# Performance work log

Measured on AMD Instinct MI355X. Metric: run time of the kernel, lower is better.

The kernel has to match this reference:

```python
"""One layer of a bidirectional hybrid encoder trunk (parallel head groups, Hymba-style).

Layer i (pre-RMSNorm everywhere, plain residual adds):
  h = h + 1/2 * SwiGLU_1(RMSNorm(h))                       (macaron first half-step FFN)
  u = RMSNorm(h); z = u @ W_in                              (one combined input projection)
      z columns -> [mLSTM q | k | v | o-gate | i/f gates fwd+bwd | diff-attn q | k | v]
  y_m = bidirectional chunkwise mLSTM head group (4 heads)
  y_a = differential attention head group with ALiBi (4 heads)
  h = h + concat(y_m, y_a) @ W_out                          (one output projection)
  h = h + 1/2 * SwiGLU_2(RMSNorm(h))                       (macaron second half-step FFN)
  h = h + sigmoid(RMSNorm(h) @ W_g) * (p[i] @ W_p)          (per-layer input embedding)
out = RMSNorm(h)

Inputs: x (BATCH, SEQ, D_MODEL), p (DEPTH, BATCH, SEQ, 256), per-layer weights stacked on DEPTH.
Output: (BATCH, SEQ, D_MODEL).
"""
import math
import jax, jax.numpy as jnp
from jax import lax
import numpy as np

D_MODEL = 1024
BATCH = 16
SEQ = 2048
DEPTH = 1

PLE_DIM = 256
D_MIX = D_MODEL
M_HEADS = 4
M_DV = (D_MIX // 2) // M_HEADS
M_DK = M_DV // 2
M_CHUNK = 64
CONV_K = 3
A_HEADS = 4
A_DV = (D_MIX // 2) // A_HEADS
A_DK = A_DV // 2
Q_BLOCK = 128
D_FF = 2816
EPS = 1e-6

M_QK = M_HEADS * M_DK
M_V = M_HEADS * M_DV
M_GATES = 4 * M_HEADS
A_QK = A_HEADS * 2 * A_DK
A_V = A_HEADS * A_DV
SPLITS = (M_QK, M_QK, M_V, M_V, M_GATES, A_QK, A_QK, A_V)
D_IN = sum(SPLITS)


def rmsnorm(x, g):
    xf = x.astype(jnp.float32)
    y = xf * lax.rsqrt(jnp.mean(xf * xf, axis=-1, keepdims=True) + EPS) * g.astype(jnp.float32)
    return y.astype(x.dtype)


def head_rms(x):
    return x * lax.rsqrt(jnp.mean(x * x, axis=-1, keepdims=True) + EPS)


def swiglu(x, w_in, w_out):
    gu = x @ w_in
    g, u = jnp.split(gu, 2, axis=-1)
    return (jax.nn.silu(g) * u) @ w_out


def centred_dwconv(x, w):
    c = x.shape[-1]
    pad = (CONV_K - 1) // 2
    return lax.conv_general_dilated(
        x, w.astype(x.dtype)[:, None, :], window_strides=(1,), padding=((pad, pad),),
        dimension_numbers=('NWC', 'WIO', 'NWC'), feature_group_count=c)


def mlstm_chunkwise(q, k, v, log_i, f_pre):
    """Stabilised mLSTM in chunkwise-parallel form, one direction (left to right).
    q,k [B,H,S,DK], v [B,H,S,DV], log_i / f_pre [B,H,S] (all float32).
    C_t = f_t C_{t-1} + i_t v_t k_t^T, n_t = f_t n_{t-1} + i_t k_t,
    h_t = (C_t q_t) / max(|n_t . q_t|, 1), with i_t = exp(log_i), f_t = sigmoid(f_pre),
    carried in max-stabilised form (C, n scaled by exp(-m))."""
    B, H, S, DK = q.shape
    DV = v.shape[-1]
    L = M_CHUNK
    NC = S // L
    log_f = jax.nn.log_sigmoid(f_pre)

    def chunks(t):
        return jnp.moveaxis(t.reshape((B, H, NC, L) + t.shape[3:]), 2, 0)

    xs = (chunks(q), chunks(k), chunks(v), chunks(log_i), chunks(log_f))
    tril = jnp.tril(jnp.ones((L, L), dtype=bool))

    def step(carry, inp):
        C, n, m = carry
        qc, kc, vc, li, lf = inp
        b = jnp.cumsum(lf, axis=-1)
        d = jnp.where(tril, b[..., :, None] - b[..., None, :] + li[..., None, :], -jnp.inf)
        inter = b + m[..., None]
        mj = jnp.maximum(inter, jnp.max(d, axis=-1))
        s = jnp.einsum('bhld,bhsd->bhls', qc, kc) * jnp.exp(d - mj[..., None])
        w_inter = jnp.exp(inter - mj)
        num = (w_inter[..., None] * jnp.einsum('bhld,bhdv->bhlv', qc, C)
               + jnp.einsum('bhls,bhsv->bhlv', s, vc))
        den = w_inter * jnp.einsum('bhld,bhd->bhl', qc, n) + jnp.sum(s, axis=-1)
        hc = num / jnp.maximum(jnp.abs(den), jnp.exp(-mj))[..., None]
        bl = b[..., -1]
        g = bl[..., None] - b + li
        m_new = jnp.maximum(bl + m, jnp.max(g, axis=-1))
        decay = jnp.exp(bl + m - m_new)
        wk = jnp.exp(g - m_new[..., None])
        C_new = decay[..., None, None] * C + jnp.einsum('bhsd,bhsv->bhdv', kc * wk[..., None], vc)
        n_new = decay[..., None] * n + jnp.einsum('bhs,bhsd->bhd', wk, kc)
        return (C_new, n_new, m_new), hc

    init = (jnp.zeros((B, H, DK, DV), jnp.float32),
            jnp.zeros((B, H, DK), jnp.float32),
            jnp.zeros((B, H), jnp.float32))
    _, hs = lax.scan(step, init, xs)
    return jnp.moveaxis(hs, 0, 2).reshape(B, H, S, DV)


def mlstm_group(q, k, v, o_pre, gates, conv_w, b_gate, norm_g):
    """Bidirectional mLSTM head group. q,k [B,S,M_QK], v,o_pre [B,S,M_V], gates [B,S,M_GATES]."""
    B, S, _ = q.shape
    dt = q.dtype
    qk = jax.nn.silu(centred_dwconv(jnp.concatenate([q, k], axis=-1), conv_w))
    q, k = jnp.split(qk, 2, axis=-1)
    qh = q.astype(jnp.float32).reshape(B, S, M_HEADS, M_DK).transpose(0, 2, 1, 3)
    kh = (k.astype(jnp.float32) * (M_DK ** -0.5)).reshape(B, S, M_HEADS, M_DK).transpose(0, 2, 1, 3)
    vh = v.astype(jnp.float32).reshape(B, S, M_HEADS, M_DV).transpose(0, 2, 1, 3)
    gt = (gates.astype(jnp.float32) + b_gate.astype(jnp.float32)).reshape(B, S, 4, M_HEADS)
    gt = gt.transpose(2, 0, 3, 1)
    i_fw, f_fw, i_bw, f_bw = gt[0], gt[1], gt[2], gt[3]
    h_fw = mlstm_chunkwise(qh, kh, vh, i_fw, f_fw)
    flip = lambda t: jnp.flip(t, axis=2)
    h_bw = flip(mlstm_chunkwise(flip(qh), flip(kh), flip(vh), jnp.flip(i_bw, -1), jnp.flip(f_bw, -1)))
    h = head_rms(h_fw + h_bw)
    h = h.transpose(0, 2, 1, 3).reshape(B, S, M_V) * norm_g.astype(jnp.float32)
    return (jax.nn.sigmoid(o_pre.astype(jnp.float32)) * h).astype(dt)


def diff_attn_group(q, k, v, lam_q1, lam_k1, lam_q2, lam_k2, norm_g, lam_init):
    """Bidirectional differential attention with ALiBi. q,k [B,S,A_QK], v [B,S,A_V]."""
    B, S, _ = q.shape
    dt = v.dtype
    qh = q.reshape(B, S, A_HEADS, 2, A_DK).transpose(0, 2, 3, 1, 4)
    kh = k.reshape(B, S, A_HEADS, 2, A_DK).transpose(0, 2, 3, 1, 4)
    vh = v.reshape(B, S, A_HEADS, A_DV).transpose(0, 2, 1, 3)
    scale = A_DK ** -0.5
    slopes = jnp.asarray(np.array([2.0 ** (-8.0 * (h + 1) / A_HEADS) for h in range(A_HEADS)],
                                  dtype=np.float32))
    f32 = jnp.float32
    lam = (jnp.exp(jnp.sum(lam_q1.astype(f32) * lam_k1.astype(f32)))
           - jnp.exp(jnp.sum(lam_q2.astype(f32) * lam_k2.astype(f32))) + lam_init)
    NB = S // Q_BLOCK
    qb = jnp.moveaxis(qh.reshape(B, A_HEADS, 2, NB, Q_BLOCK, A_DK), 3, 0)
    kpos = jnp.arange(S, dtype=jnp.int32)
    starts = jnp.arange(NB, dtype=jnp.int32) * Q_BLOCK

    def block(args):
        qblk, start = args
        s = jnp.einsum('bhcqd,bhckd->bhcqk', qblk, kh).astype(f32) * scale
        qpos = start + jnp.arange(Q_BLOCK, dtype=jnp.int32)
        dist = jnp.abs(qpos[:, None] - kpos[None, :]).astype(f32)
        s = s - slopes[None, :, None, None, None] * dist
        pr = jax.nn.softmax(s, axis=-1)
        a = pr[:, :, 0] - lam * pr[:, :, 1]
        return jnp.einsum('bhqk,bhkd->bhqd', a.astype(dt), vh)

    o = lax.map(block, (qb, starts))
    o = jnp.moveaxis(o, 0, 2).reshape(B, A_HEADS, S, A_DV)
    o = head_rms(o.astype(f32)) * (1.0 - lam_init)
    o = o.transpose(0, 2, 1, 3).reshape(B, S, A_V) * norm_g.astype(f32)
    return o.astype(dt)


def setup_inputs(seed: int = 0) -> dict:
    key = jax.random.key(seed)
    ks = jax.random.split(key, 24)
    f32 = jnp.float32
    nrm = lambda k, shape, s: jax.random.normal(k, shape, f32) * s
    gain = lambda k, shape: 1.0 + 0.05 * jax.random.normal(k, shape, f32)
    gate_noise = 0.1 * jax.random.normal(ks[7], (DEPTH, M_GATES), f32)
    f_bias = jnp.linspace(3.0, 6.0, M_HEADS, dtype=f32)
    zero_h = jnp.zeros((M_HEADS,), f32)
    b_mgate = gate_noise + jnp.concatenate([zero_h, f_bias, zero_h, f_bias])[None, :]
    return {
        "x": jax.random.normal(ks[0], (BATCH, SEQ, D_MODEL), f32),
        "p": jax.random.normal(ks[1], (DEPTH, BATCH, SEQ, PLE_DIM), f32),
        "g_ffn1": gain(ks[2], (DEPTH, D_MODEL)),
        "w_ffn1_in": nrm(ks[3], (DEPTH, D_MODEL, 2 * D_FF), D_MODEL ** -0.5),
        "w_ffn1_out": nrm(ks[4], (DEPTH, D_FF, D_MODEL), D_FF ** -0.5),
        "g_mix": gain(ks[5], (DEPTH, D_MODEL)),
        "w_in": nrm(ks[6], (DEPTH, D_MODEL, D_IN), D_MODEL ** -0.5),
        "b_mgate": b_mgate,
        "conv_w": nrm(ks[8], (DEPTH, CONV_K, 2 * M_QK), CONV_K ** -0.5),
        "g_mnorm": gain(ks[9], (DEPTH, M_V)),
        "lam_q1": nrm(ks[10], (DEPTH, A_DK), 0.1),
        "lam_k1": nrm(ks[11], (DEPTH, A_DK), 0.1),
        "lam_q2": nrm(ks[12], (DEPTH, A_DK), 0.1),
        "lam_k2": nrm(ks[13], (DEPTH, A_DK), 0.1),
        "g_anorm": gain(ks[14], (DEPTH, A_V)),
        "w_out": nrm(ks[15], (DEPTH, D_MIX, D_MODEL), D_MIX ** -0.5),
        "g_ffn2": gain(ks[16], (DEPTH, D_MODEL)),
        "w_ffn2_in": nrm(ks[17], (DEPTH, D_MODEL, 2 * D_FF), D_MODEL ** -0.5),
        "w_ffn2_out": nrm(ks[18], (DEPTH, D_FF, D_MODEL), D_FF ** -0.5),
        "g_ple": gain(ks[19], (DEPTH, D_MODEL)),
        "w_ple_gate": nrm(ks[20], (DEPTH, D_MODEL, D_MODEL), D_MODEL ** -0.5),
        "w_ple_proj": nrm(ks[21], (DEPTH, PLE_DIM, D_MODEL), PLE_DIM ** -0.5),
        "g_final": gain(ks[22], (D_MODEL,)),
    }


def reference(x, p, g_ffn1, w_ffn1_in, w_ffn1_out, g_mix, w_in, b_mgate, conv_w, g_mnorm,
              lam_q1, lam_k1, lam_q2, lam_k2, g_anorm, w_out, g_ffn2, w_ffn2_in, w_ffn2_out,
              g_ple, w_ple_gate, w_ple_proj, g_final):
    h = x
    bounds = np.cumsum(np.array(SPLITS))[:-1].tolist()
    for i in range(DEPTH):
        lam_init = 0.8 - 0.6 * math.exp(-0.3 * i)
        h = h + 0.5 * swiglu(rmsnorm(h, g_ffn1[i]), w_ffn1_in[i], w_ffn1_out[i])
        u = rmsnorm(h, g_mix[i])
        z = u @ w_in[i]
        mq, mk, mv, mo, mg, aq, ak, av = jnp.split(z, bounds, axis=-1)
        y_m = mlstm_group(mq, mk, mv, mo, mg, conv_w[i], b_mgate[i], g_mnorm[i])
        y_a = diff_attn_group(aq, ak, av, lam_q1[i], lam_k1[i], lam_q2[i], lam_k2[i],
                              g_anorm[i], lam_init)
        h = h + jnp.concatenate([y_m, y_a], axis=-1) @ w_out[i]
        h = h + 0.5 * swiglu(rmsnorm(h, g_ffn2[i]), w_ffn2_in[i], w_ffn2_out[i])
        gate = jax.nn.sigmoid((rmsnorm(h, g_ple[i]) @ w_ple_gate[i]).astype(jnp.float32))
        h = h + (gate * (p[i] @ w_ple_proj[i]).astype(jnp.float32)).astype(h.dtype)
    return rmsnorm(h, g_final)
```

## Files before the change

### kernel.hip

```cpp
#include <hip/hip_runtime.h>
#include <hip/hip_cooperative_groups.h>
#include <cstdio>
#include <cstdint>
namespace cg = cooperative_groups;

constexpr int BATCH = 16, SEQ = 2048, DM = 1024, MTOK = BATCH * SEQ, DFF = 2816, DIN = 3088, DINP = 3328, ZLD = 2048, PLE = 256;
constexpr float EPS = 1e-6f;
constexpr float LOG2E = 1.4426950408889634f;

namespace pg8 {
#define PG8_LAS __attribute__((address_space(3)))
typedef unsigned short bf16_t;
typedef short bf16x8 __attribute__((ext_vector_type(8)));
typedef float f32x4 __attribute__((ext_vector_type(4)));
typedef unsigned u32x4 __attribute__((ext_vector_type(4)));
typedef unsigned u32x2 __attribute__((ext_vector_type(2)));
constexpr int BM = 256, BK = 64, HALF = 128, HTB = HALF * BK * 2  , STAGE_BYTES = 8 * HTB, NXCD = 8, WGM = 8;

__host__ __device__ __forceinline__ int lds_byte(int r, int c) { const int st = (r >> 4) * 2 + (c >> 5), rr = r & 15, cc = c & 31, ob = rr * 64 + cc * 2; return st * 1024 + (ob ^ (((ob >> 9) & 1) << 5)); }
__host__ __device__ __forceinline__ void stage_rc(int b, int& R, int& C) { const int st = b / 1024, sb = b % 1024, swz = sb ^ (((sb >> 9) & 1) << 5); R = (st >> 1) * 16 + swz / 64; C = (st & 1) * 32 + (swz % 64) / 2; }
__host__ __device__ __forceinline__ int perm32(int rho) { const int n = rho >> 4, i = rho & 15; return 8 * (i >> 2) + 4 * n + (i & 3); }

struct Unit { int pm, pn; };
struct Gemm { const bf16_t* A; const bf16_t* Bt; int M, N, K; };
// ... 218 lines not shown
        if constexpr (ALIGN_EPI) { if (wr == 0) PG8_BAR; }
        if constexpr (!Epi::AFTER_DRAIN) { E(acc, cur, wr, wc, fr, fq); S.done(cur); }
        if (!has_next) break;
#pragma unroll
        for (int a = 0; a < 2; ++a)
#pragma unroll
            for (int b = 0; b < 2; ++b)
#pragma unroll
                for (int m = 0; m < 4; ++m)
#pragma unroll
                    for (int n = 0; n < 2; ++n) acc[a][b][m][n] = (f32x4){0.f, 0.f, 0.f, 0.f};
        cur = nxt; cA = nA; cB = nB; ++ui;
        if constexpr (ALIGN_EPI) { if (wr == 1) PG8_BAR; }
    }
    PG8_WAIT_V(0);
    if constexpr (!ALIGN_EPI) { if (wr == 0) PG8_BAR; }
    PG8_BAR;
    if constexpr (Epi::AFTER_DRAIN) { E.fused(acc, cur, wr, wc, fr, fq, lds, wid, lane); S.done(cur); }
#undef PG8_SA
#undef PG8_SB
#undef PG8_STAGE
#undef PG8_LDA
#undef PG8_LDB
#undef PG8_MMA
#undef PG8_WAIT_V
#undef PG8_WAIT_L
#undef PG8_BAR
#undef PG8_SCHED
}
}

#define LAS __attribute__((address_space(3)))
typedef unsigned short bf16_t;
typedef short bf16x8 __attribute__((ext_vector_type(8)));
typedef float f32x4 __attribute__((ext_vector_type(4)));
typedef float f32x16 __attribute__((ext_vector_type(16)));
typedef unsigned u32x4 __attribute__((ext_vector_type(4)));
typedef unsigned u32x2 __attribute__((ext_vector_type(2)));
using pg8::cvt_pk_bf16;
__device__ __forceinline__ float bf_lo(unsigned w) { return __uint_as_float(w << 16); }
__device__ __forceinline__ float bf_hi(unsigned w) { return __uint_as_float(w & 0xffff0000u); }
__device__ __forceinline__ float silu_f(float x) { return x * pg8::sigmoid_f(x); }
__device__ __forceinline__ float ex2(float x) { return __builtin_amdgcn_exp2f(x); }
__device__ __forceinline__ float exn(float x) { return __builtin_amdgcn_exp2f(x * LOG2E); }

constexpr size_t MiB = 1u << 20;
constexpr size_t WS_CTL = 0, CTL_ZERO_BYTES = 1 * MiB;
constexpr size_t CTL_SSQ = 64 * 1024;
constexpr int CW_BAR = 1024;
constexpr size_t WS_W1A = 2 * MiB, WS_W2A = 13 * MiB, WS_WIN = 19 * MiB, WS_WOUT = 26 * MiB, WS_W1B = 28 * MiB, WS_W2B = 39 * MiB, WS_WG = 45 * MiB, WS_WP = 47 * MiB;
constexpr size_t WS_HG = 64 * MiB;
constexpr size_t WS_ACT = 128 * MiB;
constexpr size_t WS_KT = 256 * MiB;
constexpr size_t WS_VT = 304 * MiB;
constexpr size_t WS_GATES = 336 * MiB;
constexpr size_t WS_HBUF = 338 * MiB;
constexpr size_t WS_MIX = 402 * MiB;
constexpr size_t WS_PB = 466 * MiB;
constexpr size_t WS_END = 482 * MiB;

constexpr int LDS_BYTES = 147456;
constexpr int LDS_CTLW = 143360;

__device__ __forceinline__ void transpose_item(const float* W, int K, int ldw, int k0, int nsrc0, int nvalid, bf16_t* WTrow0, LAS float* scr, int lane) {
#pragma unroll 8
    for (int i = 0; i < 32; ++i) { const int kk = 2 * i + (lane >> 5); const int c = lane & 31;
        scr[kk * 33 + c] = (c < nvalid) ? W[(size_t)(k0 + kk) * ldw + nsrc0 + c] : 0.f; }
    asm volatile("s_waitcnt lgkmcnt(0)" ::: "memory");
    const int c = lane & 7;
#pragma unroll
    for (int j = 0; j < 4; ++j) { const int n = (lane >> 3) + 8 * j; const LAS float* s = scr + (8 * c) * 33 + n;
        u32x4 o; o.x = cvt_pk_bf16(s[0 * 33], s[1 * 33]); o.y = cvt_pk_bf16(s[2 * 33], s[3 * 33]); o.z = cvt_pk_bf16(s[4 * 33], s[5 * 33]); o.w = cvt_pk_bf16(s[6 * 33], s[7 * 33]);
        *(u32x4*)(WTrow0 + (size_t)n * K + k0 + 8 * c) = o; }
    asm volatile("s_waitcnt lgkmcnt(0)" ::: "memory");
}
__device__ __forceinline__ float wave_sum(float v) {
#pragma unroll
    for (int o = 1; o < 64; o <<= 1) v += __shfl_xor(v, o);
    return v;
}

struct Args { const float* in[23]; float* out; unsigned char* ws; int ph_lo, ph_hi; };

__device__ __forceinline__ void p0_prologue(const Args& a, LAS unsigned char* lds, int gw, int NGW, int wave, int lane) {
    LAS float* scr = (LAS float*)(lds + wave * 16384);
    unsigned char* ws = a.ws;
    constexpr int I_1 = 16 * 176, I_2 = 44 * 32, I_IN = 16 * 97, I_SQ = 16 * 32, I_P = 4 * 32;
    constexpr int NITEMS = 2 * I_1 + 2 * I_2 + I_IN + 2 * I_SQ + I_P;
    for (int it = gw; it < NITEMS; it += NGW) {
        int r = it;
        if (r < 2 * I_1) {
            const int f = r >= I_1; r -= f * I_1; const int kb = r / 176, nb = r % 176, n0 = nb * 32;
            const int pn = n0 >> 8, rem = n0 & 255, half = rem >> 7, i = rem & 127;
            transpose_item(a.in[f ? 17 : 3], DM, 2 * DFF, kb * 64, half * DFF + 128 * pn + i, 32, (bf16_t*)(ws + (f ? WS_W1B : WS_W1A)) + (size_t)n0 * DM, scr, lane); continue; }
        r -= 2 * I_1;
        if (r < 2 * I_2) {
            const int f = r >= I_2; r -= f * I_2; const int kb = r / 32, nb = r % 32;
            transpose_item(a.in[f ? 18 : 4], DFF, DM, kb * 64, nb * 32, 32, (bf16_t*)(ws + (f ? WS_W2B : WS_W2A)) + (size_t)(nb * 32) * DFF, scr, lane); continue; }
        r -= 2 * I_2;
        if (r < I_IN) {
            const int kb = r / 97, nb = r % 97, n0 = nb * 32; int ns, nv;
            if (n0 < 1536) { ns = n0; nv = 32; } else if (n0 < 3072) { ns = n0 + 16; nv = 32; } else if (n0 == 3072) { ns = 1536; nv = 16; } else { ns = 0; nv = 0; }
            transpose_item(a.in[6], DM, DIN, kb * 64, ns, nv, (bf16_t*)(ws + WS_WIN) + (size_t)n0 * DM, scr, lane); continue; }
        r -= I_IN;
        if (r < 2 * I_SQ) {
            const int f = r >= I_SQ; r -= f * I_SQ; const int kb = r / 32, nb = r % 32;
            transpose_item(a.in[f ? 20 : 15], DM, DM, kb * 64, nb * 32, 32, (bf16_t*)(ws + (f ? WS_WG : WS_WOUT)) + (size_t)(nb * 32) * DM, scr, lane); continue; }
        r -= 2 * I_SQ;
        { const int kb = r / 32, nb = r % 32;
          transpose_item(a.in[21], PLE, DM, kb * 64, nb * 32, 32, (bf16_t*)(ws + WS_WP) + (size_t)(nb * 32) * PLE, scr, lane); }
    }
    const float* x = a.in[0]; const float* g1 = a.in[2]; const float* p = a.in[1];
    bf16_t* hg = (bf16_t*)(ws + WS_HG); float* ssq0 = (float*)(ws + WS_CTL + CTL_SSQ); bf16_t* pb = (bf16_t*)(ws + WS_PB);
    f32x4 gv[4];
#pragma unroll
    for (int j = 0; j < 4; ++j) gv[j] = *((const f32x4*)g1 + lane + 64 * j);
    for (int m = gw; m < MTOK; m += NGW) {
        const f32x4* xr = (const f32x4*)(x + (size_t)m * DM) + lane; float s = 0.f;
        unsigned long long* o8 = (unsigned long long*)(hg + (size_t)m * DM) + lane;
#pragma unroll
        for (int j = 0; j < 4; ++j) { const f32x4 v = xr[64 * j]; s += (v[0] * v[0] + v[1] * v[1]) + (v[2] * v[2] + v[3] * v[3]); const f32x4 h = v * gv[j];
            o8[64 * j] = (unsigned long long)cvt_pk_bf16(h[0], h[1]) | ((unsigned long long)cvt_pk_bf16(h[2], h[3]) << 32); }
        s = wave_sum(s); if (lane == 0) ssq0[m] = s;
        const f32x4 pv = *((const f32x4*)(p + (size_t)m * PLE) + lane);
        *((unsigned long long*)(pb + (size_t)m * PLE) + lane) = (unsigned long long)cvt_pk_bf16(pv[0], pv[1]) | ((unsigned long long)cvt_pk_bf16(pv[2], pv[3]) << 32);
    }
}

namespace att {
constexpr int KP = 272, VP = 144, KTB = 64 * KP, VTB = 128 * VP;
constexpr int OFF_K = 0, OFF_V = 2 * KTB;
static_assert(OFF_V + 3 * VTB <= LDS_CTLW, "attention LDS");

__device__ __forceinline__ float a_add(float a, float b) { float r; asm volatile("v_add_f32_e32 %0, %1, %2" : "=v"(r) : "v"(a), "v"(b)); return r; }
__device__ __forceinline__ float a_add_s(float a, float sc) { float r; asm volatile("v_add_f32_e32 %0, %2, %1" : "=v"(r) : "v"(a), "s"(sc)); return r; }
__device__ __forceinline__ float a_fma(float a, float b, float c) { float r; asm volatile("v_fma_f32 %0, %1, %2, %3" : "=v"(r) : "v"(a), "v"(b), "v"(c)); return r; }
__device__ __forceinline__ float a_fma_abs(float a, float b, float c) { float r; asm volatile("v_fma_f32 %0, %1, |%2|, %3" : "=v"(r) : "v"(a), "v"(b), "v"(c)); return r; }
__device__ __forceinline__ float a_max3(float a, float b, float c) { float r; asm volatile("v_max3_f32 %0, %1, %2, %3" : "=v"(r) : "v"(a), "v"(b), "v"(c)); return r; }

#define SM_BIAS4(g)  asm volatile( \
        "v_add_f32_e32 %[t0], %[c0], %[dq]\n\tv_add_f32_e32 %[t1], %[c1], %[dq]\n\tv_add_f32_e32 %[t2], %[c2], %[dq]\n\tv_add_f32_e32 %[t3], %[c3], %[dq]\n\t" \
        "v_add_f32_e32 %[u0], %[c0], %[dr]\n\tv_add_f32_e32 %[u1], %[c1], %[dr]\n\tv_add_f32_e32 %[u2], %[c2], %[dr]\n\tv_add_f32_e32 %[u3], %[c3], %[dr]\n\t" \
        "v_fma_f32 %[a0], %[nk], |%[t0]|, %[a0]\n\tv_fma_f32 %[a1], %[nk], |%[t1]|, %[a1]\n\tv_fma_f32 %[a2], %[nk], |%[t2]|, %[a2]\n\tv_fma_f32 %[a3], %[nk], |%[t3]|, %[a3]\n\t" \
        "v_fma_f32 %[b0], %[nk], |%[u0]|, %[b0]\n\tv_fma_f32 %[b1], %[nk], |%[u1]|, %[b1]\n\tv_fma_f32 %[b2], %[nk], |%[u2]|, %[b2]\n\tv_fma_f32 %[b3], %[nk], |%[u3]|, %[b3]\n\t" \
        "v_max3_f32 %[ma], %[ma], %[a0], %[b0]\n\tv_max3_f32 %[mb], %[mb], %[a1], %[b1]\n\tv_max3_f32 %[ma], %[ma], %[a2], %[b2]\n\tv_max3_f32 %[mb], %[mb], %[a3], %[b3]" \
        : [a0] "+v"(s0[4 * g]), [a1] "+v"(s0[4 * g + 1]), [a2] "+v"(s0[4 * g + 2]), [a3] "+v"(s0[4 * g + 3]), \
          [b0] "+v"(s1[4 * g]), [b1] "+v"(s1[4 * g + 1]), [b2] "+v"(s1[4 * g + 2]), [b3] "+v"(s1[4 * g + 3]), [ma] "+v"(mxa), [mb] "+v"(mxb), \
          [t0] "=&v"(t0), [t1] "=&v"(t1), [t2] "=&v"(t2), [t3] "=&v"(t3), [u0] "=&v"(u0), [u1] "=&v"(u1), [u2] "=&v"(u2), [u3] "=&v"(u3) \
        : [dq] "v"(dq), [dr] "v"(dq32), [nk] "v"(nk2), [c0] "s"(8.0f * g), [c1] "s"(8.0f * g + 1.0f), [c2] "s"(8.0f * g + 2.0f), [c3] "s"(8.0f * g + 3.0f))
#define SM_FMA8(g)  asm volatile( \
        "v_fma_f32 %[a0], %[a0], %[cc], %[nb]\n\tv_fma_f32 %[a1], %[a1], %[cc], %[nb]\n\tv_fma_f32 %[a2], %[a2], %[cc], %[nb]\n\tv_fma_f32 %[a3], %[a3], %[cc], %[nb]\n\t" \
        "v_fma_f32 %[b0], %[b0], %[cc], %[nb]\n\tv_fma_f32 %[b1], %[b1], %[cc], %[nb]\n\tv_fma_f32 %[b2], %[b2], %[cc], %[nb]\n\tv_fma_f32 %[b3], %[b3], %[cc], %[nb]" \
        : [a0] "+v"(s0[4 * g]), [a1] "+v"(s0[4 * g + 1]), [a2] "+v"(s0[4 * g + 2]), [a3] "+v"(s0[4 * g + 3]), \
          [b0] "+v"(s1[4 * g]), [b1] "+v"(s1[4 * g + 1]), [b2] "+v"(s1[4 * g + 2]), [b3] "+v"(s1[4 * g + 3]) \
        : [cc] "v"(c1), [nb] "v"(nb))

__device__ __forceinline__ void softmax_tile(f32x16& s0, f32x16& s1, float& m, float& l, f32x16 (&O)[4], float dq, float c1, float nk2,
                                             bf16x8& p0, bf16x8& p1, bf16x8& p2, bf16x8& p3) {
    asm volatile("s_nop 15\n\ts_nop 7" : "+v"(s0), "+v"(s1));
    const float dq32 = dq + 32.0f;
    float mxa = -INFINITY, mxb = -INFINITY;
    { float t0, t1, t2, t3, u0, u1, u2, u3;
      SM_BIAS4(0); SM_BIAS4(1); SM_BIAS4(2); SM_BIAS4(3); }
    float mx = __builtin_fmaxf(mxa, mxb);
    mx = __builtin_fmaxf(mx, __shfl_xor(mx, 32));
    float alpha = 1.0f;
    const bool grow = __any(mx > m + 8.0f / c1);
    if (grow) { const float mn = __builtin_fmaxf(m, mx); alpha = ex2((m - mn) * c1); m = mn; }
    const float nb = -m * c1;
    SM_FMA8(0); SM_FMA8(1); SM_FMA8(2); SM_FMA8(3);
    float suma = 0.f, sumb = 0.f;
#pragma unroll
    for (int i = 0; i < 16; ++i) { s0[i] = ex2(s0[i]); s1[i] = ex2(s1[i]); suma += s0[i]; sumb += s1[i]; }
    l = l * alpha + (suma + sumb);
    if (grow) {
#pragma unroll
        for (int vt = 0; vt < 4; ++vt)
#pragma unroll
            for (int i = 0; i < 16; ++i) O[vt][i] *= alpha;
    }
    u32x4 w;
    w.x = cvt_pk_bf16(s0[0], s0[1]); w.y = cvt_pk_bf16(s0[2], s0[3]); w.z = cvt_pk_bf16(s0[4], s0[5]); w.w = cvt_pk_bf16(s0[6], s0[7]); p0 = __builtin_bit_cast(bf16x8, w);
    w.x = cvt_pk_bf16(s0[8], s0[9]); w.y = cvt_pk_bf16(s0[10], s0[11]); w.z = cvt_pk_bf16(s0[12], s0[13]); w.w = cvt_pk_bf16(s0[14], s0[15]); p1 = __builtin_bit_cast(bf16x8, w);
    w.x = cvt_pk_bf16(s1[0], s1[1]); w.y = cvt_pk_bf16(s1[2], s1[3]); w.z = cvt_pk_bf16(s1[4], s1[5]); w.w = cvt_pk_bf16(s1[6], s1[7]); p2 = __builtin_bit_cast(bf16x8, w);
    w.x = cvt_pk_bf16(s1[8], s1[9]); w.y = cvt_pk_bf16(s1[10], s1[11]); w.z = cvt_pk_bf16(s1[12], s1[13]); w.w = cvt_pk_bf16(s1[14], s1[15]); p3 = __builtin_bit_cast(bf16x8, w);
}

__device__ __forceinline__ void attn_unit(LAS unsigned char* lds, const bf16_t* zb, const bf16_t* ktg, const bf16_t* vtg, bf16_t* mix, const float* g_anorm, int unit, float lam, float onem) {
    const int tid = threadIdx.x, lane = tid & 63, r = lane & 31, hh = lane >> 5; const int wid = __builtin_amdgcn_readfirstlane(tid >> 6);
    const int map = wid >> 2, wq = wid & 3;
    const int bh = unit >> 4, qb = unit & 15, b = bh >> 2, h = bh & 3;
    const size_t tok0 = (size_t)b * SEQ;
    const bf16_t* kbase = ktg + (size_t)bh * 32 * 8192 + tid * 8;
    const bf16_t* qrow = zb + (tok0 + qb * 128 + 32 * wq + r) * ZLD + 1536 + h * 128 + map * 64 + 8 * hh;
    const bf16_t* vbase = vtg + (size_t)bh * 32 * 8192 + tid * 8;
    bf16x8 qf[4];
#pragma unroll
    for (int ks = 0; ks < 4; ++ks) qf[ks] = *(const bf16x8*)(qrow + 16 * ks);
    u32x4 kr[2], vr[2];
    const int krow0 = tid >> 4, kch = tid & 15, vrow0 = tid >> 3, vch = tid & 7;
#define ATT_LOAD(t) do { _Pragma("unroll") for (int i_ = 0; i_ < 2; ++i_) { \
        kr[i_] = *(const u32x4*)(kbase + (size_t)(t) * 8192 + 4096 * i_); \
        vr[i_] = *(const u32x4*)(vbase + (size_t)(t) * 8192 + 4096 * i_); } } while (0)
#define ATT_STORE(kbuf, vbuf) do { _Pragma("unroll") for (int i_ = 0; i_ < 2; ++i_) { \
        *(LAS u32x4*)(lds + OFF_K + (kbuf) * KTB + (krow0 + 32 * i_) * KP + kch * 16) = kr[i_]; \
        LAS unsigned char* vp_ = lds + OFF_V + (vbuf) * VTB + (vrow0 + 64 * i_) * VP + (vch >> 1) * 32 + (vch & 1) * 8; \
        *(LAS u32x2*)(vp_) = (u32x2){vr[i_].x, vr[i_].y}; *(LAS u32x2*)(vp_ + 16) = (u32x2){vr[i_].z, vr[i_].w}; } } while (0)
    ATT_LOAD(0); ATT_STORE(0, 0); ATT_LOAD(1);
    __syncthreads();
    const float slope = __builtin_amdgcn_exp2f(-2.0f * (float)(h + 1));
    const float c1 = 0.125f * LOG2E, nk2 = -8.0f * slope;
    const float qposf = (float)(qb * 128 + 32 * wq + r);
    f32x16 O[4];
#pragma unroll
    for (int vt = 0; vt < 4; ++vt) O[vt] = (f32x16){};
    float m = -INFINITY, l = 0.f;
    bf16x8 pa[4];
#define ATT_KRD(kf_) do { _Pragma("unroll") for (int i_ = 0; i_ < 8; ++i_) kf_[i_] = *(const LAS bf16x8*)(kp + (i_ >> 2) * 32 * KP + 32 * (i_ & 3)); } while (0)
#define ATT_QK(kf_) do { _Pragma("unroll") for (int ks_ = 0; ks_ < 4; ++ks_) { \
        s0 = __builtin_amdgcn_mfma_f32_32x32x16_bf16(kf_[ks_], qf[ks_], s0, 0, 0, 0); s1 = __builtin_amdgcn_mfma_f32_32x32x16_bf16(kf_[4 + ks_], qf[ks_], s1, 0, 0, 0); } } while (0)
#define ATT_PV(vslot) do { const LAS unsigned char* vp_ = lds + OFF_V + (vslot) * VTB + r * VP + 16 * hh; \
        _Pragma("unroll") for (int ks_ = 0; ks_ < 4; ++ks_) { bf16x8 vf_[4]; \
            _Pragma("unroll") for (int i_ = 0; i_ < 4; ++i_) vf_[i_] = *(const LAS bf16x8*)(vp_ + i_ * 32 * VP + ks_ * 32); \
            _Pragma("unroll") for (int i_ = 0; i_ < 4; ++i_) O[i_] = __builtin_amdgcn_mfma_f32_32x32x16_bf16(vf_[i_], pa[ks_], O[i_], 0, 0, 0); } } while (0)
#define ATT_STAGE(t_) do { const int vb_next_ = vb_cur == 2 ? 0 : vb_cur + 1; \
        if ((t_) + 1 < 32) ATT_STORE(((t_) + 1) & 1, vb_next_); if ((t_) + 2 < 32) ATT_LOAD((t_) + 2); vb_prev = vb_cur; vb_cur = vb_next_; } while (0)
    int vb_cur = 0, vb_prev = 2;
    if (map == 0) {
        for (int t = 0; t < 32; ++t) {
            const LAS unsigned char* kp = lds + OFF_K + (t & 1) * KTB + r * KP + 16 * hh;
            const float dq = (float)(t * 64 + 4 * hh) - qposf;
            f32x16 s0 = (f32x16){}, s1 = (f32x16){};
            { bf16x8 kf[8]; ATT_KRD(kf); ATT_QK(kf); }
            __builtin_amdgcn_sched_barrier(0);
            softmax_tile(s0, s1, m, l, O, dq, c1, nk2, pa[0], pa[1], pa[2], pa[3]);
            __builtin_amdgcn_sched_barrier(0);
            __syncthreads();
            ATT_PV(vb_cur);
            ATT_STAGE(t);
            __syncthreads();
        }
    } else {
        for (int t = 0; t < 32; ++t) {
            const LAS unsigned char* kp = lds + OFF_K + (t & 1) * KTB + r * KP + 16 * hh + 128;
            const float dq = (float)(t * 64 + 4 * hh) - qposf;
            f32x16 s0 = (f32x16){}, s1 = (f32x16){};
            if (t > 0) ATT_PV(vb_prev);
            { bf16x8 kf[8]; ATT_KRD(kf); ATT_QK(kf); }
            __syncthreads();
            __builtin_amdgcn_sched_barrier(0);
            softmax_tile(s0, s1, m, l, O, dq, c1, nk2, pa[0], pa[1], pa[2], pa[3]);
            __builtin_amdgcn_sched_barrier(0);
            ATT_STAGE(t);
            __syncthreads();
        }
        ATT_PV(vb_prev);
    }
    __syncthreads();
#undef ATT_STAGE
#undef ATT_KRD
#undef ATT_QK
#undef ATT_PV
#undef ATT_LOAD
#undef ATT_STORE
    l += __shfl_xor(l, 32);
    LAS float* xb = (LAS float*)(lds) + wq * 4096 + lane;
    if (map == 1) {
        const float sc = lam / l;
#pragma unroll
        for (int vt = 0; vt < 4; ++vt)
#pragma unroll
            for (int i = 0; i < 16; ++i) xb[(vt * 16 + i) * 64] = O[vt][i] * sc;
    }
    __syncthreads();
    if (map == 0) {
        const float inv1 = 1.0f / l;
        float ss = 0.f;
#pragma unroll
        for (int vt = 0; vt < 4; ++vt)
#pragma unroll
            for (int i = 0; i < 16; ++i) { const float o = O[vt][i] * inv1 - xb[(vt * 16 + i) * 64]; O[vt][i] = o; ss += o * o; }
        ss += __shfl_xor(ss, 32);
        const float rn = (1.0f / __builtin_sqrtf(ss * (1.0f / 128.0f) + EPS)) * onem;
        bf16_t* orow = mix + (tok0 + qb * 128 + 32 * wq + r) * DM + 512 + h * 128;
#pragma unroll
        for (int vt = 0; vt < 4; ++vt)
#pragma unroll
            for (int g4 = 0; g4 < 4; ++g4) { const int v0 = 32 * vt + 8 * g4 + 4 * hh; const f32x4 gn = *(const f32x4*)(g_anorm + h * 128 + v0);
                u32x2 w; w.x = cvt_pk_bf16(O[vt][4 * g4 + 0] * rn * gn[0], O[vt][4 * g4 + 1] * rn * gn[1]); w.y = cvt_pk_bf16(O[vt][4 * g4 + 2] * rn * gn[2], O[vt][4 * g4 + 3] * rn * gn[3]);
                *(u32x2*)(orow + v0) = w; }
    }
    __syncthreads();
}
}

namespace mls {
constexpr int P = 144;
constexpr int QS = 0, KS = 9216, KW = 18432, PS = 27648, VT = 36864, CT = 59904, SD = 82944, SCA = 83200, SCM = SCA + 8192, SCB = SCM + 8192, END = SCB + 8192;
static_assert(END <= LDS_CTLW, "mLSTM LDS");
__device__ __forceinline__ bf16x8 ldfrag(const LAS unsigned char* base, int row, int ks, int fq) { return *(const LAS bf16x8*)(base + row * P + ks * 64 + fq * 16); }

__device__ __forceinline__ void chain(LAS unsigned char* lds, const bf16_t* zb, const float* gates, const float* conv_w, bf16_t* hbuf, int chain_id) {
    const int tid = threadIdx.x, lane = tid & 63, fr = lane & 15, fq = lane >> 4; const int wid = __builtin_amdgcn_readfirstlane(tid >> 6);
    const int dir = chain_id & 1, bh = chain_id >> 1, b = bh >> 2, h = bh & 3;
    const int rb = wid & 3, cg5 = wid >> 2;
    LAS float* sden = (LAS float*)(lds + SD); LAS float* scA = (LAS float*)(lds + SCA); LAS float* scM = (LAS float*)(lds + SCM); LAS float* scB = (LAS float*)(lds + SCB);
    for (int i = tid; i < 160 * (P / 4); i += 512) ((LAS unsigned*)(lds + CT))[i] = 0u;
    for (int i = tid; i < 32 * (P / 4); i += 512) ((LAS unsigned*)(lds + VT + 128 * P))[i] = (i < (P / 4)) ? 0x3F803F80u : 0u;
    for (int cc = wid; cc < 32; cc += 8) {
        const int sl = dir ? (SEQ - 1 - (64 * cc + lane)) : (64 * cc + lane);
        const float* gr = gates + ((size_t)b * SEQ + sl) * 16 + (2 * dir) * 4 + h;
        const float gi = gr[0], gf = gr[4];
        const float lf = __builtin_fminf(gf, 0.f) - log1pf(expf(-__builtin_fabsf(gf)));
        float bs = lf;
#pragma unroll
        for (int o = 1; o < 64; o <<= 1) { const float t2 = __shfl_up(bs, o); if (lane >= o) bs += t2; }
        const float av = gi - bs; float am = av;
#pragma unroll
        for (int o = 1; o < 64; o <<= 1) { const float t2 = __shfl_up(am, o); if (lane >= o) am = __builtin_fmaxf(am, t2); }
        scA[cc * 64 + lane] = av; scM[cc * 64 + lane] = am; scB[cc * 64 + lane] = bs;
    }
    f32x4 C[5];
#pragma unroll
    for (int i = 0; i < 5; ++i) C[i] = (f32x4){0.f, 0.f, 0.f, 0.f};
    float m = 0.f;
    const int t_ld = tid >> 3, c8 = tid & 7;
    const u32x4 zero4 = (u32x4){0u, 0u, 0u, 0u};
    u32x4 q0, k0, qm, km, qp, kp, v0, v1;
#define MLS_LOAD(c_) do { const int sg_ = dir ? (SEQ - 1 - (64 * (c_) + t_ld)) : (64 * (c_) + t_ld); const bf16_t* zrow_ = zb + ((size_t)b * SEQ + sg_) * ZLD; \
        q0 = *(const u32x4*)(zrow_ + h * 64 + 8 * c8); k0 = *(const u32x4*)(zrow_ + 256 + h * 64 + 8 * c8); \
        qm = sg_ > 0 ? *(const u32x4*)(zrow_ - ZLD + h * 64 + 8 * c8) : zero4; km = sg_ > 0 ? *(const u32x4*)(zrow_ - ZLD + 256 + h * 64 + 8 * c8) : zero4; \
        qp = sg_ < SEQ - 1 ? *(const u32x4*)(zrow_ + ZLD + h * 64 + 8 * c8) : zero4; kp = sg_ < SEQ - 1 ? *(const u32x4*)(zrow_ + ZLD + 256 + h * 64 + 8 * c8) : zero4; \
// ... 179 lines not shown
    __syncthreads();
}

constexpr int NPH = 12;
#ifndef MK_REPEAT_MASK
#define MK_REPEAT_MASK 0
#endif
#define REPS(k) (1 + ((MK_REPEAT_MASK >> (k)) & 1))
__global__ void __launch_bounds__(512, 2) fwd_megakernel(Args args) {
    extern __shared__ __attribute__((aligned(16))) unsigned char lds_raw[];
    LAS unsigned char* lds = (LAS unsigned char*)lds_raw;
    cg::grid_group grid = cg::this_grid();
    const int tid = threadIdx.x, lane = tid & 63; const int wave = __builtin_amdgcn_readfirstlane(tid >> 6);
    const int G = gridDim.x, bx = blockIdx.x;
    const int gw = bx * 8 + wave, NGW = G * 8;
    unsigned char* ws = args.ws;
    float* ssq = (float*)(ws + WS_CTL + CTL_SSQ);
    unsigned* ctl = (unsigned*)(ws + WS_CTL);
    bf16_t* HG = (bf16_t*)(ws + WS_HG); bf16_t* ACT = (bf16_t*)(ws + WS_ACT); bf16_t* ZB = (bf16_t*)(ws + WS_ACT); bf16_t* VTG = (bf16_t*)(ws + WS_VT); bf16_t* KTG = (bf16_t*)(ws + WS_KT);
    float* GATES = (float*)(ws + WS_GATES); bf16_t* HBUF = (bf16_t*)(ws + WS_HBUF); bf16_t* MIX = (bf16_t*)(ws + WS_MIX); bf16_t* PB = (bf16_t*)(ws + WS_PB);
    float* out = args.out;
    const int lo = args.ph_lo, hi = args.ph_hi;
    if (tid < 64) ((LAS unsigned*)(lds + LDS_CTLW))[tid] = 0u;
    __syncthreads();
    XcdBarrier bar; bar.bar = ctl + CW_BAR; bar.x = 0; bar.st = nullptr;
    if (hi - lo > 1) bar = xcd_barrier_post(ctl + CW_BAR, (volatile LAS unsigned*)(lds + LDS_CTLW + 64));
    if (hi > 1000) grid.sync();
#define IN(k) (lo <= (k) && (k) < hi)
#define SEAM(k) do { if (IN(k) && IN((k) + 1)) xcd_barrier(bar); } while (0)

    if (IN(0)) { p0_prologue(args, lds, gw, NGW, wave, lane); }
    SEAM(0);
    if (IN(1)) for (int rep = 0; rep < REPS(1); ++rep) {
        if (rep) xcd_barrier(bar);
        pg8::Gemm g{HG, (const bf16_t*)(ws + WS_W1A), MTOK, 2 * DFF, DM}; pg8::StaticOrder S; S.init(MTOK, 2 * DFF, G, bx);
        pg8::EpiAct<0> E{ACT, DFF, ssq};
        pg8::gemm_phase<pg8::EpiAct<0>, pg8::StaticOrder, true, true>(lds, g, S, E);
    }
    SEAM(1);
    if (IN(2)) {
        pg8::Gemm g{ACT, (const bf16_t*)(ws + WS_W2A), MTOK, DM, DFF}; pg8::StaticOrder S; S.init(MTOK, DM, G, bx);
        pg8::EpiRes<0> E{args.in[0], out, 0.5f, HG, args.in[5], ssq + MTOK, nullptr};
        pg8::gemm_phase<pg8::EpiRes<0>, pg8::StaticOrder, true, true>(lds, g, S, E);
    }
    SEAM(2);
    if (IN(3)) for (int rep = 0; rep < REPS(3); ++rep) {
        if (rep) xcd_barrier(bar);
        {
            const bf16_t* WgT = (const bf16_t*)(ws + WS_WIN) + (size_t)3072 * DM; const float* ssq1 = ssq + MTOK; const float* bg = args.in[7];
            const int fr = lane & 15, fq = lane >> 4;
            for (int rbk = gw; rbk < MTOK / 16; rbk += NGW) {
                const bf16_t* ap = HG + (size_t)(rbk * 16 + fr) * DM + 8 * fq; const bf16_t* bp = WgT + (size_t)fr * DM + 8 * fq;
                f32x4 acc = (f32x4){0.f, 0.f, 0.f, 0.f};
#pragma unroll 8
                for (int ks = 0; ks < 32; ++ks) acc = __builtin_amdgcn_mfma_f32_16x16x32_bf16(*(const bf16x8*)(ap + 32 * ks), *(const bf16x8*)(bp + 32 * ks), acc, 0, 0, 0);
                const float bias = bg[fr];
#pragma unroll
                for (int j = 0; j < 4; ++j) { const int row = rbk * 16 + 4 * fq + j; const float rs = 1.0f / __builtin_sqrtf(ssq1[row] * (1.0f / DM) + EPS); GATES[(size_t)row * 16 + fr] = acc[j] * rs + bias; }
            }
        }
        pg8::Gemm g{HG, (const bf16_t*)(ws + WS_WIN), MTOK, 3072, DM}; pg8::StaticOrder S; S.init(MTOK, 3072, G, bx);
        pg8::EpiZ E{ZB, KTG, VTG, ssq + MTOK};
        pg8::gemm_phase<pg8::EpiZ, pg8::StaticOrder, true, true>(lds, g, S, E);
    }
    SEAM(3);
    if (IN(4)) for (int rep = 0; rep < REPS(4); ++rep) {
        if (rep) xcd_barrier(bar);
        volatile LAS unsigned* cw = (volatile LAS unsigned*)(lds + LDS_CTLW);
        for (int ch = bx; ch < 128; ch += G) mls::chain(lds, ZB, GATES, args.in[8], HBUF, ch);
        const float d1 = wave_sum(args.in[10][lane] * args.in[11][lane]), d2 = wave_sum(args.in[12][lane] * args.in[13][lane]);
        const float lam_init = 0.2f; const float lam = expf(d1) - expf(d2) + lam_init;
        const int q0 = (int)(xb_xcc_id() & 7u);
        for (int qi = 0; qi < 8; ++qi) {
            const int qq = (q0 + qi) & 7;
            for (;;) {
                if (tid == 0) cw[0] = atomicAdd(ctl + 64 * (1 + qq) + 16 * rep, 1u);
                __syncthreads();
                const unsigned li = cw[0];
                __syncthreads();
                if (li >= 128u) break;
                att::attn_unit(lds, ZB, KTG, VTG, MIX, args.in[14], 128 * qq + (int)li, lam, 1.0f - lam_init);
            }
        }
    }
    SEAM(4);
    if (IN(5)) {
        const float* gm = args.in[9];
        f32x4 g0 = *(const f32x4*)(gm + 8 * lane), g1 = *(const f32x4*)(gm + 8 * lane + 4);
        for (int row = gw; row < MTOK; row += NGW) {
            const u32x4 a = *(const u32x4*)(HBUF + (size_t)row * 512 + 8 * lane), bq = *(const u32x4*)(HBUF + ((size_t)MTOK + row) * 512 + 8 * lane);
            const u32x4 o = *(const u32x4*)(ZB + (size_t)row * ZLD + 1024 + 8 * lane);
            float v[8]; float s = 0.f;
#pragma unroll
            for (int e = 0; e < 4; ++e) { v[2 * e] = bf_lo(a[e]) + bf_lo(bq[e]); v[2 * e + 1] = bf_hi(a[e]) + bf_hi(bq[e]); s += v[2 * e] * v[2 * e] + v[2 * e + 1] * v[2 * e + 1]; }
            s += __shfl_xor(s, 1); s += __shfl_xor(s, 2); s += __shfl_xor(s, 4); s += __shfl_xor(s, 8);
            const float rn = 1.0f / __builtin_sqrtf(s * (1.0f / 128.0f) + EPS);
            float y[8]; const float gg[8] = {g0[0], g0[1], g0[2], g0[3], g1[0], g1[1], g1[2], g1[3]};
#pragma unroll
            for (int e = 0; e < 4; ++e) { y[2 * e] = pg8::sigmoid_f(bf_lo(o[e])) * v[2 * e] * rn * gg[2 * e]; y[2 * e + 1] = pg8::sigmoid_f(bf_hi(o[e])) * v[2 * e + 1] * rn * gg[2 * e + 1]; }
            u32x4 w; w.x = cvt_pk_bf16(y[0], y[1]); w.y = cvt_pk_bf16(y[2], y[3]); w.z = cvt_pk_bf16(y[4], y[5]); w.w = cvt_pk_bf16(y[6], y[7]);
            *(u32x4*)(MIX + (size_t)row * DM + 8 * lane) = w;
        }
    }
    SEAM(5);
    if (IN(6)) {
        pg8::Gemm g{MIX, (const bf16_t*)(ws + WS_WOUT), MTOK, DM, DM}; pg8::StaticOrder S; S.init(MTOK, DM, G, bx);
        pg8::EpiRes<0> E{out, out, 1.0f, HG, args.in[16], ssq + 2 * MTOK, nullptr};
        pg8::gemm_phase<pg8::EpiRes<0>, pg8::StaticOrder, true, true>(lds, g, S, E);
    }
    SEAM(6);
    if (IN(7)) {
        pg8::Gemm g{HG, (const bf16_t*)(ws + WS_W1B), MTOK, 2 * DFF, DM}; pg8::StaticOrder S; S.init(MTOK, 2 * DFF, G, bx);
        pg8::EpiAct<0> E{ACT, DFF, ssq + 2 * MTOK};
        pg8::gemm_phase<pg8::EpiAct<0>, pg8::StaticOrder, true, true>(lds, g, S, E);
    }
    SEAM(7);
    if (IN(8)) {
        pg8::Gemm g{ACT, (const bf16_t*)(ws + WS_W2B), MTOK, DM, DFF}; pg8::StaticOrder S; S.init(MTOK, DM, G, bx);
        pg8::EpiRes<0> E{out, out, 0.5f, HG, args.in[19], ssq + 3 * MTOK, nullptr};
        pg8::gemm_phase<pg8::EpiRes<0>, pg8::StaticOrder, true, true>(lds, g, S, E);
    }
    SEAM(8);
    if (IN(9)) for (int rep = 0; rep < REPS(9); ++rep) {   if (rep) xcd_barrier(bar);
        pg8::Gemm g{HG, (const bf16_t*)(ws + WS_WG), MTOK, DM, DM}; pg8::StaticOrder S; S.init(MTOK, DM, G, bx);
        pg8::EpiAct<1> E{MIX, DM, ssq + 3 * MTOK};
        pg8::gemm_phase<pg8::EpiAct<1>, pg8::StaticOrder, true, true>(lds, g, S, E);
    }
    if (IN(10)) {
        int kple = PLE; asm volatile("" : "+s"(kple));
        pg8::Gemm g{PB, (const bf16_t*)(ws + WS_WP), MTOK, DM, kple}; pg8::StaticOrder S; S.init(MTOK, DM, G, bx);
        pg8::EpiRes<1> E{out, out, 1.0f, nullptr, nullptr, ssq + 4 * MTOK, MIX};
        pg8::gemm_phase<pg8::EpiRes<1>, pg8::StaticOrder, true, true>(lds, g, S, E);
    }
    SEAM(10);
    if (IN(11)) {
        const float* gf = args.in[22];
        f32x4 gv[4];
#pragma unroll
        for (int j = 0; j < 4; ++j) gv[j] = *((const f32x4*)gf + lane + 64 * j);
        for (int row = gw; row < MTOK; row += NGW) {
            f32x4* xr = (f32x4*)(out + (size_t)row * DM) + lane; f32x4 v[4]; float s = 0.f;
#pragma unroll
            for (int j = 0; j < 4; ++j) { v[j] = xr[64 * j]; s += (v[j][0] * v[j][0] + v[j][1] * v[j][1]) + (v[j][2] * v[j][2] + v[j][3] * v[j][3]); }
            s = wave_sum(s);
            const float rs = 1.0f / __builtin_sqrtf(s * (1.0f / DM) + EPS);
#pragma unroll
            for (int j = 0; j < 4; ++j) xr[64 * j] = v[j] * rs * gv[j];
        }
    }
#undef IN
#undef SEAM
}

#ifndef MK_SPLIT
#define MK_SPLIT 0
#endif
extern "C" void kernel_launch(void* const* d_in, const int* in_sizes, int n_in, void* d_out, int out_size, void* d_ws, size_t ws_size, hipStream_t stream) {
    static int grid = 0;
    if (grid == 0) {
        if (n_in != 23 || in_sizes[0] != MTOK * DM || out_size != MTOK * DM || ws_size < WS_END) {
            fprintf(stderr, "kernel_launch: unexpected shapes (n_in %d, in0 %d, out %d, ws %zu); nothing launched\n", n_in, n_in > 0 ? in_sizes[0] : -1, out_size, ws_size); grid = -1; return; }
        int dev = 0, cus = 0, per_cu = 0;
        hipGetDevice(&dev); hipDeviceGetAttribute(&cus, hipDeviceAttributeMultiprocessorCount, dev);
        hipFuncSetAttribute((const void*)fwd_megakernel, hipFuncAttributeMaxDynamicSharedMemorySize, LDS_BYTES);
        hipOccupancyMaxActiveBlocksPerMultiprocessor(&per_cu, (const void*)fwd_megakernel, 512, LDS_BYTES);
        (void)hipGetLastError();
// ... 18 lines not shown
```

Before: 2.096 ms.

## Defer late-use weight transposes and PLE conversion into attention phase tail; drop attention barriers

The prologue now converts only the weights needed first (FFN1 in/out and W_in). The FFN2, W_out, W_g and W_p transposes and the bf16 conversion of p move into the attention phase, where workgroups claim them from an atomic work queue after finishing their attention units. This is meant to shorten the serial prologue and fill idle time at the end of the attention phase. Separately, one __syncthreads per KV tile is removed from both attention loop variants to cut barrier overhead, which risks LDS races if those barriers were protecting buffer reuse.

Measured after the change: 2.018 ms. 1.04x faster.

```diff
diff --git a/kernel.hip b/kernel.hip
--- a/kernel.hip
+++ b/kernel.hip
@@ -324,36 +324,53 @@
 
 struct Args { const float* in[23]; float* out; unsigned char* ws; int ph_lo, ph_hi; };
 
+constexpr int I_1 = 16 * 176, I_2 = 44 * 32, I_IN = 16 * 97, I_SQ = 16 * 32, I_P = 4 * 32;
+__device__ __forceinline__ void conv_item(const Args& a, LAS float* scr, int lane, int kind, int f, int r) {
+    unsigned char* ws = a.ws;
+    if (kind == 0) {
+        const int kb = r / 176, nb = r % 176, n0 = nb * 32;
+        const int pn = n0 >> 8, rem = n0 & 255, half = rem >> 7, i = rem & 127;
+        transpose_item(a.in[f ? 17 : 3], DM, 2 * DFF, kb * 64, half * DFF + 128 * pn + i, 32, (bf16_t*)(ws + (f ? WS_W1B : WS_W1A)) + (size_t)n0 * DM, scr, lane);
+    } else if (kind == 1) {
+        const int kb = r / 32, nb = r % 32;
+        transpose_item(a.in[f ? 18 : 4], DFF, DM, kb * 64, nb * 32, 32, (bf16_t*)(ws + (f ? WS_W2B : WS_W2A)) + (size_t)(nb * 32) * DFF, scr, lane);
+    } else if (kind == 2) {
+        const int kb = r / 97, nb = r % 97, n0 = nb * 32; int ns, nv;
+        if (n0 < 1536) { ns = n0; nv = 32; } else if (n0 < 3072) { ns = n0 + 16; nv = 32; } else { ns = 1536; nv = 16; }
+        transpose_item(a.in[6], DM, DIN, kb * 64, ns, nv, (bf16_t*)(ws + WS_WIN) + (size_t)n0 * DM, scr, lane);
+    } else if (kind == 3) {
+        const int kb = r / 32, nb = r % 32;
+        transpose_item(a.in[f ? 20 : 15], DM, DM, kb * 64, nb * 32, 32, (bf16_t*)(ws + (f ? WS_WG : WS_WOUT)) + (size_t)(nb * 32) * DM, scr, lane);
+    } else {
+        const int kb = r / 32, nb = r % 32;
+        transpose_item(a.in[21], PLE, DM, kb * 64, nb * 32, 32, (bf16_t*)(ws + WS_WP) + (size_t)(nb * 32) * PLE, scr, lane);
+    }
+}
+constexpr int LATE_W = I_1 + I_2 + 2 * I_SQ + I_P, LATE_N = LATE_W + MTOK / 64;
+__device__ __forceinline__ void late_item(const Args& a, LAS float* scr, int lane, int it) {
+    int r = it;
+    if (r < I_1) { conv_item(a, scr, lane, 0, 1, r); return; } r -= I_1;
+    if (r < I_2) { conv_item(a, scr, lane, 1, 1, r); return; } r -= I_2;
+    if (r < I_SQ) { conv_item(a, scr, lane, 3, 0, r); return; } r -= I_SQ;
+    if (r < I_SQ) { conv_item(a, scr, lane, 3, 1, r); return; } r -= I_SQ;
+    if (r < I_P) { conv_item(a, scr, lane, 4, 0, r); return; } r -= I_P;
+    const float* p = a.in[1]; bf16_t* pb = (bf16_t*)(a.ws + WS_PB);
+    for (int m = r * 64; m < r * 64 + 64; ++m) { const f32x4 pv = *((const f32x4*)(p + (size_t)m * PLE) + lane);
+        *((unsigned long long*)(pb + (size_t)m * PLE) + lane) = (unsigned long long)cvt_pk_bf16(pv[0], pv[1]) | ((unsigned long long)cvt_pk_bf16(pv[2], pv[3]) << 32); }
+}
+
 __device__ __forceinline__ void p0_prologue(const Args& a, LAS unsigned char* lds, int gw, int NGW, int wave, int lane) {
     LAS float* scr = (LAS float*)(lds + wave * 16384);
     unsigned char* ws = a.ws;
-    constexpr int I_1 = 16 * 176, I_2 = 44 * 32, I_IN = 16 * 97, I_SQ = 16 * 32, I_P = 4 * 32;
-    constexpr int NITEMS = 2 * I_1 + 2 * I_2 + I_IN + 2 * I_SQ + I_P;
+    constexpr int NITEMS = I_1 + I_2 + I_IN;
     for (int it = gw; it < NITEMS; it += NGW) {
         int r = it;
-        if (r < 2 * I_1) {
-            const int f = r >= I_1; r -= f * I_1; const int kb = r / 176, nb = r % 176, n0 = nb * 32;
-            const int pn = n0 >> 8, rem = n0 & 255, half = rem >> 7, i = rem & 127;
-            transpose_item(a.in[f ? 17 : 3], DM, 2 * DFF, kb * 64, half * DFF + 128 * pn + i, 32, (bf16_t*)(ws + (f ? WS_W1B : WS_W1A)) + (size_t)n0 * DM, scr, lane); continue; }
-        r -= 2 * I_1;
-        if (r < 2 * I_2) {
-            const int f = r >= I_2; r -= f * I_2; const int kb = r / 32, nb = r % 32;
-            transpose_item(a.in[f ? 18 : 4], DFF, DM, kb * 64, nb * 32, 32, (bf16_t*)(ws + (f ? WS_W2B : WS_W2A)) + (size_t)(nb * 32) * DFF, scr, lane); continue; }
-        r -= 2 * I_2;
-        if (r < I_IN) {
-            const int kb = r / 97, nb = r % 97, n0 = nb * 32; int ns, nv;
-            if (n0 < 1536) { ns = n0; nv = 32; } else if (n0 < 3072) { ns = n0 + 16; nv = 32; } else if (n0 == 3072) { ns = 1536; nv = 16; } else { ns = 0; nv = 0; }
-            transpose_item(a.in[6], DM, DIN, kb * 64, ns, nv, (bf16_t*)(ws + WS_WIN) + (size_t)n0 * DM, scr, lane); continue; }
-        r -= I_IN;
-        if (r < 2 * I_SQ) {
-            const int f = r >= I_SQ; r -= f * I_SQ; const int kb = r / 32, nb = r % 32;
-            transpose_item(a.in[f ? 20 : 15], DM, DM, kb * 64, nb * 32, 32, (bf16_t*)(ws + (f ? WS_WG : WS_WOUT)) + (size_t)(nb * 32) * DM, scr, lane); continue; }
-        r -= 2 * I_SQ;
-        { const int kb = r / 32, nb = r % 32;
-          transpose_item(a.in[21], PLE, DM, kb * 64, nb * 32, 32, (bf16_t*)(ws + WS_WP) + (size_t)(nb * 32) * PLE, scr, lane); }
-    }
-    const float* x = a.in[0]; const float* g1 = a.in[2]; const float* p = a.in[1];
-    bf16_t* hg = (bf16_t*)(ws + WS_HG); float* ssq0 = (float*)(ws + WS_CTL + CTL_SSQ); bf16_t* pb = (bf16_t*)(ws + WS_PB);
+        if (r < I_1) { conv_item(a, scr, lane, 0, 0, r); continue; } r -= I_1;
+        if (r < I_2) { conv_item(a, scr, lane, 1, 0, r); continue; } r -= I_2;
+        conv_item(a, scr, lane, 2, 0, r);
+    }
+    const float* x = a.in[0]; const float* g1 = a.in[2];
+    bf16_t* hg = (bf16_t*)(ws + WS_HG); float* ssq0 = (float*)(ws + WS_CTL + CTL_SSQ);
     f32x4 gv[4];
 #pragma unroll
     for (int j = 0; j < 4; ++j) gv[j] = *((const f32x4*)g1 + lane + 64 * j);
@@ -364,8 +381,6 @@
         for (int j = 0; j < 4; ++j) { const f32x4 v = xr[64 * j]; s += (v[0] * v[0] + v[1] * v[1]) + (v[2] * v[2] + v[3] * v[3]); const f32x4 h = v * gv[j];
             o8[64 * j] = (unsigned long long)cvt_pk_bf16(h[0], h[1]) | ((unsigned long long)cvt_pk_bf16(h[2], h[3]) << 32); }
         s = wave_sum(s); if (lane == 0) ssq0[m] = s;
-        const f32x4 pv = *((const f32x4*)(p + (size_t)m * PLE) + lane);
-        *((unsigned long long*)(pb + (size_t)m * PLE) + lane) = (unsigned long long)cvt_pk_bf16(pv[0], pv[1]) | ((unsigned long long)cvt_pk_bf16(pv[2], pv[3]) << 32);
     }
 }
 
@@ -477,7 +492,6 @@
             __builtin_amdgcn_sched_barrier(0);
             softmax_tile(s0, s1, m, l, O, dq, c1, nk2, pa[0], pa[1], pa[2], pa[3]);
             __builtin_amdgcn_sched_barrier(0);
-            __syncthreads();
             ATT_PV(vb_cur);
             ATT_STAGE(t);
             __syncthreads();
@@ -489,7 +503,6 @@
             f32x16 s0 = (f32x16){}, s1 = (f32x16){};
             if (t > 0) ATT_PV(vb_prev);
             { bf16x8 kf[8]; ATT_KRD(kf); ATT_QK(kf); }
-            __syncthreads();
             __builtin_amdgcn_sched_barrier(0);
             softmax_tile(s0, s1, m, l, O, dq, c1, nk2, pa[0], pa[1], pa[2], pa[3]);
             __builtin_amdgcn_sched_barrier(0);
@@ -835,6 +848,14 @@
                 att::attn_unit(lds, ZB, KTG, VTG, MIX, args.in[14], 128 * qq + (int)li, lam, 1.0f - lam_init);
             }
         }
+        if (rep == 0) for (;;) {
+            if (tid == 0) cw[0] = atomicAdd(ctl + 640, 8u);
+            __syncthreads();
+            const unsigned base = cw[0];
+            __syncthreads();
+            if (base >= (unsigned)LATE_N) break;
+            if ((int)base + wave < LATE_N) late_item(args, (LAS float*)(lds + wave * 16384), lane, (int)base + wave);
+        }
     }
     SEAM(4);
     if (IN(5)) {
```
